# Optimization experiments

Measured on AMD Instinct MI355X. Metric: run time of the kernel, lower is better.

The kernel has to match this reference:

```python
import math
import jax, jax.numpy as jnp
from jax import lax

D_MODEL = 2048
BATCH = 1
SEQ = 16384
DEPTH = 4
DEC_BATCH = 8
DEC_SEQ = 64
PAST_LEN = 2048

CHUNK = 64
N_MIXERS = 3
ROPE_THETA = 10000.0
EPS = 1e-6

A_HD = 64
A_VD = 2 * A_HD
A_HEADS = D_MODEL // A_VD
A_W = A_HEADS * A_VD
Q_BLOCK = 128

R_DK = 256
R_HEADS = D_MODEL // R_DK
R_DV = 2 * R_DK
R_QK = R_HEADS * R_DK
R_V = R_HEADS * R_DV

M_CHUNK = 128
M_GROUPS = 8
M_W = 2 * D_MODEL
M_GD = M_W // M_GROUPS

N_A = (DEPTH + 2) // 3
N_B = (DEPTH + 1) // 3
N_C = DEPTH // 3


def rms_norm(x, w):
    xf = x.astype(jnp.float32)
    y = xf * lax.rsqrt(jnp.mean(xf * xf, axis=-1, keepdims=True) + EPS)
    return (y * w.astype(jnp.float32)).astype(x.dtype)


def rms_norm_plain(x):
    xf = x.astype(jnp.float32)
    return xf * lax.rsqrt(jnp.mean(xf * xf, axis=-1, keepdims=True) + EPS)


def split_heads(x, heads):
    return x.reshape(x.shape[:-1] + (heads, x.shape[-1] // heads))


def rope(x, pos):
    d = x.shape[-1]
    inv = ROPE_THETA ** (-jnp.arange(0, d, 2, dtype=jnp.float32) / d)
    ang = pos.astype(jnp.float32)[:, None] * inv[None, :]
    cos = jnp.cos(ang)[None, :, None, :]
    sin = jnp.sin(ang)[None, :, None, :]
    xf = x.astype(jnp.float32)
    x1, x2 = xf[..., : d // 2], xf[..., d // 2:]
    return jnp.concatenate([x1 * cos - x2 * sin, x2 * cos + x1 * sin], axis=-1).astype(x.dtype)


def diff_lambda(lq1, lk1, lq2, lk2, lam_init):
    f = lambda a: a.astype(jnp.float32)
    return jnp.exp(jnp.sum(f(lq1) * f(lk1))) - jnp.exp(jnp.sum(f(lq2) * f(lk2))) + lam_init


def diff_project(h, pos, w_in, q_gain, k_gain):
    z = h @ w_in
    q, k, v, g = jnp.split(z, 4, axis=-1)
    q = rope(rms_norm(split_heads(q, 2 * A_HEADS), q_gain), pos)
    k = rope(rms_norm(split_heads(k, 2 * A_HEADS), k_gain), pos)
    v = split_heads(v, A_HEADS)
    return q, k, v, g


def diff_attend(q, k, v, q_pos, k_pos, lam):
    b, t = q.shape[:2]
    s_len = k.shape[1]
    sc = jnp.einsum('bthd,bshd->bhts', q.astype(jnp.float32), k.astype(jnp.float32)) * (A_HD ** -0.5)
    visible = k_pos[None, :] < ((q_pos // CHUNK + 1) * CHUNK)[:, None]
    sc = jnp.where(visible[None, None], sc, -jnp.inf)
    p = jax.nn.softmax(sc, axis=-1).reshape(b, A_HEADS, 2, t, s_len)
    a = p[:, :, 0] - lam * p[:, :, 1]
    return jnp.einsum('bhts,bshe->bthe', a, v.astype(jnp.float32))


def diff_output(o, g, sub_gain, lam_init, w_out):
    o = rms_norm(o, sub_gain) * (1.0 - lam_init)
    o = o.reshape(o.shape[:2] + (A_W,)).astype(g.dtype) * jax.nn.silu(g)
    return o @ w_out


def diff_attn_prompt(h, pos, w_in, w_out, q_gain, k_gain, lam, lam_init, sub_gain):
    q, k, v, g = diff_project(h, pos, w_in, q_gain, k_gain)
    b, s = h.shape[:2]
    nb = s // Q_BLOCK
    qb = jnp.moveaxis(q.reshape(b, nb, Q_BLOCK, 2 * A_HEADS, A_HD), 1, 0)
    pb = pos.reshape(nb, Q_BLOCK)
    o = lax.map(lambda blk: diff_attend(blk[0], k, v, blk[1], pos, lam), (qb, pb))
    o = jnp.moveaxis(o, 0, 1).reshape(b, s, A_HEADS, A_VD)
    return diff_output(o, g, sub_gain, lam_init, w_out), k, v


def diff_attn_sample(h, pos, k_past, v_past, w_in, w_out, q_gain, k_gain, lam, lam_init, sub_gain):
    q, k, v, g = diff_project(h, pos, w_in, q_gain, k_gain)
    k_all = jnp.concatenate([k_past.astype(k.dtype), k], axis=1)
    v_all = jnp.concatenate([v_past.astype(v.dtype), v], axis=1)
    k_pos = jnp.arange(k_all.shape[1], dtype=jnp.int32)
    o = diff_attend(q, k_all, v_all, pos, k_pos, lam)
    return diff_output(o, g, sub_gain, lam_init, w_out), k, v


def ret_log_gamma():
    return jnp.log1p(-(2.0 ** (-5.0 - jnp.arange(R_HEADS, dtype=jnp.float32))))


def ret_project(h, pos, w_in):
    z = h @ w_in
    q, k, v, g = jnp.split(z, [R_QK, 2 * R_QK, 2 * R_QK + R_V], axis=-1)
    q = rope(split_heads(q, R_HEADS), pos)
    k = rope(split_heads(k, R_HEADS), pos) * (R_DK ** -0.5)
    v = split_heads(v, R_HEADS)
    return q, k, v, g


def retention_chunk(state, q, k, v):
    L = q.shape[1]
    lg = ret_log_gamma()
    idx = jnp.arange(L, dtype=jnp.float32)
    diff = idx[:, None] - idx[None, :]
    decay = jnp.where(diff >= 0, jnp.exp(lg[:, None, None] * jnp.maximum(diff, 0.0)), 0.0)
    qf, kf, vf = q.astype(jnp.float32), k.astype(jnp.float32), v.astype(jnp.float32)
    inner = jnp.einsum('bihd,bjhd->bhij', qf, kf) * decay[None]
    o = jnp.einsum('bhij,bjhe->bihe', inner, vf)
    cross_decay = jnp.exp(lg[None, :] * (idx[:, None] + 1.0))
    o = o + jnp.einsum('bihd,bhde->bihe', qf, state) * cross_decay[None, :, :, None]
    k_decay = jnp.exp(lg[:, None] * (L - 1.0 - idx[None, :]))
    new_state = state * jnp.exp(lg * L)[None, :, None, None] + jnp.einsum('bjhd,bjhe,hj->bhde', kf, vf, k_decay)
    return new_state, o


def ret_output(o, g, w_out):
    o = rms_norm_plain(o)
    o = o.reshape(o.shape[:2] + (R_V,)).astype(g.dtype) * jax.nn.silu(g)
    return o @ w_out


def retention_prompt(h, pos, w_in, w_out):
    q, k, v, g = ret_project(h, pos, w_in)
    b, s = h.shape[:2]
    nc = s // CHUNK
    to_chunks = lambda a: jnp.moveaxis(a.reshape((b, nc, CHUNK) + a.shape[2:]), 1, 0)
    s0 = jnp.zeros((b, R_HEADS, R_DK, R_DV), jnp.float32)
    s_fin, o = lax.scan(lambda st, xs: retention_chunk(st, xs[0], xs[1], xs[2]), s0,
                        (to_chunks(q), to_chunks(k), to_chunks(v)))
    o = jnp.moveaxis(o, 0, 1).reshape(b, s, R_HEADS, R_DV)
    return ret_output(o, g, w_out), s_fin


def retention_sample(h, pos, state, w_in, w_out):
    q, k, v, g = ret_project(h, pos, w_in)
    s_new, o = retention_chunk(state.astype(jnp.float32), q, k, v)
    return ret_output(o, g, w_out), s_new


def cmlp_branch(h, w_in, w_out, v_gain, w_s, b_s, chunk_len):
    z = h @ w_in
    u, v, g = jnp.split(z, 3, axis=-1)
    v = rms_norm(jax.nn.gelu(v), v_gain)
    b, s = h.shape[:2]
    nc = s // chunk_len
    vc = v.reshape(b, nc, chunk_len, M_GROUPS, M_GD)
    w = jnp.tril(w_s[:, :chunk_len, :chunk_len])
    mix = jnp.einsum('gij,bcjgd->bcigd', w, vc) + b_s[:, :chunk_len].T[None, None, :, :, None]
    y = jax.nn.gelu(u) * mix.reshape(b, s, M_W).astype(u.dtype) * jax.nn.silu(g)
    return y @ w_out, v


def setup_inputs(seed: int = 0) -> dict:
    key = jax.random.key(seed)
    ks = jax.random.split(key, 24)
    nrm = lambda k, shape, scale: jax.random.normal(k, shape, jnp.float32) * scale
    gain = lambda k, shape: 1.0 + 0.01 * jax.random.normal(k, shape, jnp.float32)
    return {
        "x_prompt": nrm(ks[0], (BATCH, SEQ, D_MODEL), 1.0),
        "x_sample": nrm(ks[1], (DEC_BATCH, DEC_SEQ, D_MODEL), 1.0),
        "cache_k_attn": nrm(ks[2], (N_A, DEC_BATCH, PAST_LEN, 2 * A_HEADS, A_HD), 1.0),
        "cache_v_attn": nrm(ks[3], (N_A, DEC_BATCH, PAST_LEN, A_HEADS, A_VD), 1.0),
        "state_ret": nrm(ks[4], (N_B, DEC_BATCH, R_HEADS, R_DK, R_DV), 0.1),
        "norm_w": gain(ks[5], (DEPTH, D_MODEL)),
        "a_w_in": nrm(ks[6], (N_A, D_MODEL, 4 * A_W), D_MODEL ** -0.5),
        "a_w_out": nrm(ks[7], (N_A, A_W, D_MODEL), A_W ** -0.5),
        "a_q_gain": gain(ks[8], (N_A, A_HD)),
        "a_k_gain": gain(ks[9], (N_A, A_HD)),
        "a_lam_q1": nrm(ks[10], (N_A, A_HD), 0.1),
        "a_lam_k1": nrm(ks[11], (N_A, A_HD), 0.1),
        "a_lam_q2": nrm(ks[12], (N_A, A_HD), 0.1),
        "a_lam_k2": nrm(ks[13], (N_A, A_HD), 0.1),
        "a_sub_gain": gain(ks[14], (N_A, A_VD)),
        "r_w_in": nrm(ks[15], (N_B, D_MODEL, 2 * R_QK + 2 * R_V), D_MODEL ** -0.5),
        "r_w_out": nrm(ks[16], (N_B, R_V, D_MODEL), R_V ** -0.5),
        "c_w_in": nrm(ks[17], (N_C, D_MODEL, 3 * M_W), D_MODEL ** -0.5),
        "c_w_out": nrm(ks[18], (N_C, M_W, D_MODEL), M_W ** -0.5),
        "c_v_gain": gain(ks[19], (N_C, M_W)),
        "c_w_s": nrm(ks[20], (N_C, M_GROUPS, M_CHUNK, M_CHUNK), M_CHUNK ** -0.5),
        "c_b_s": 1.0 + nrm(ks[21], (N_C, M_GROUPS, M_CHUNK), 0.1),
    }


def reference(x_prompt, x_sample, cache_k_attn, cache_v_attn, state_ret, norm_w,
              a_w_in, a_w_out, a_q_gain, a_k_gain, a_lam_q1, a_lam_k1, a_lam_q2, a_lam_k2, a_sub_gain,
              r_w_in, r_w_out, c_w_in, c_w_out, c_v_gain, c_w_s, c_b_s):
    hp, hs = x_prompt, x_sample
    s_len = x_prompt.shape[1]
    dec_len = x_sample.shape[1]
    past = cache_k_attn.shape[2]
    pos_p = jnp.arange(s_len, dtype=jnp.int32)
    pos_s = past + jnp.arange(dec_len, dtype=jnp.int32)

    kp_l, vp_l, ks_l, vs_l = [], [], [], []
    sp_l, ss_l, vm_l = [], [], []
    for i in range(DEPTH):
        kind = i % N_MIXERS
        j = i // N_MIXERS
        np_in = rms_norm(hp, norm_w[i])
        ns_in = rms_norm(hs, norm_w[i])
        if kind == 0:
            lam_init = 0.8 - 0.6 * math.exp(-0.3 * i)
            lam = diff_lambda(a_lam_q1[j], a_lam_k1[j], a_lam_q2[j], a_lam_k2[j], lam_init)
            yp, kp, vp = diff_attn_prompt(np_in, pos_p, a_w_in[j], a_w_out[j], a_q_gain[j], a_k_gain[j],
                                          lam, lam_init, a_sub_gain[j])
            ys, kn, vn = diff_attn_sample(ns_in, pos_s, cache_k_attn[j], cache_v_attn[j], a_w_in[j], a_w_out[j],
                                          a_q_gain[j], a_k_gain[j], lam, lam_init, a_sub_gain[j])
            kp_l.append(kp); vp_l.append(vp); ks_l.append(kn); vs_l.append(vn)
        elif kind == 1:
            yp, st_p = retention_prompt(np_in, pos_p, r_w_in[j], r_w_out[j])
            ys, st_s = retention_sample(ns_in, pos_s, state_ret[j], r_w_in[j], r_w_out[j])
            sp_l.append(st_p); ss_l.append(st_s)
        else:
            yp, _ = cmlp_branch(np_in, c_w_in[j], c_w_out[j], c_v_gain[j], c_w_s[j], c_b_s[j], M_CHUNK)
            ys, v_s = cmlp_branch(ns_in, c_w_in[j], c_w_out[j], c_v_gain[j], c_w_s[j], c_b_s[j], dec_len)
            vm_l.append(v_s)
        hp = hp + yp.astype(hp.dtype)
        hs = hs + ys.astype(hs.dtype)

    return (hp, hs, jnp.stack(kp_l), jnp.stack(vp_l), jnp.stack(ks_l), jnp.stack(vs_l),
            jnp.stack(sp_l), jnp.stack(ss_l), jnp.stack(vm_l))
```

## Files before the change

kernel.hip:

```cpp
#include <hip/hip_runtime.h>
#include <cstdio>
#include <cstdint>

__device__ __forceinline__ int lane_now() { int l; asm volatile("v_mbcnt_lo_u32_b32 %0, -1, 0\n\tv_mbcnt_hi_u32_b32 %0, -1, %0" : "=v"(l)); return l; }
namespace pg8 {
#define PG8_LAS __attribute__((address_space(3)))
typedef unsigned short bf16_t;
typedef short bf16x8 __attribute__((ext_vector_type(8)));
typedef float f32x4 __attribute__((ext_vector_type(4)));
typedef unsigned u32x4 __attribute__((ext_vector_type(4)));
constexpr int BM = 256, BK = 64, HALF = 128, HTB = HALF * BK * 2, STAGE_BYTES = 8 * HTB, NXCD = 8, WGM = 4;

__host__ __device__ __forceinline__ int lds_byte(int r, int c) { const int st = (r >> 4) * 2 + (c >> 5), rr = r & 15, cc = c & 31, ob = rr * 64 + cc * 2; return st * 1024 + (ob ^ (((ob >> 9) & 1) << 5)); }
__host__ __device__ __forceinline__ void stage_rc(int b, int& R, int& C) { const int st = b / 1024, sb = b % 1024, swz = sb ^ (((sb >> 9) & 1) << 5); R = (st >> 1) * 16 + swz / 64; C = (st & 1) * 32 + (swz % 64) / 2; }
__host__ __device__ __forceinline__ int perm32(int rho) { const int n = rho >> 4, i = rho & 15; return 8 * (i >> 2) + 4 * n + (i & 3); }

struct Unit { int pm, pn; const char* a; const char* b; };
struct GemmP { int lda, ldb, nt; };

struct StaticOrder {
    int nM, nN, nwg, G, c; const char* A; const char* B; size_t ta, tb;
    __host__ __device__ void init(int nM_, int nN_, int G_, int c_, const void* A_, const void* B_, int lda, int ldb) { nM = nM_; nN = nN_; nwg = nM * nN; G = G_; c = c_; A = (const char*)A_; B = (const char*)B_; ta = (size_t)BM * lda * 2; tb = (size_t)BM * ldb * 2; }
    __host__ __device__ bool next(int i, Unit& u) const {
        const long L = (long)i * G + c; if (L >= nwg) return false;
// ... 258 lines not shown
    return b;
}
__device__ __forceinline__ void xcd_barrier_complete(unsigned* bar, unsigned x, unsigned& nloc, unsigned& nx) {
    const unsigned G = gridDim.x * gridDim.y * gridDim.z;
    unsigned sum, cnt, mine, sp = 0u;
    for (;;) {
        sum = 0u; cnt = 0u; mine = 0u;
#pragma unroll
        for (unsigned j = 0; j < 16; ++j) { const unsigned c = xb_ld(&bar[XB_XCNT(j)]); sum += c; cnt += (c > 0u) ? 1u : 0u; mine = (j == x) ? c : mine; }
        if (sum == G) break;
        __builtin_amdgcn_s_sleep(1);
        if ((++sp & 255u) == 0u) { if (xb_ld(&bar[XB_TMO])) break; if (sp > XB_SPIN_CAP) { atomicAdd(&bar[XB_TMO], 1u); break; } }
    }
    nloc = mine > 0u ? mine : 1u; nx = cnt > 0u ? cnt : 1u;
}
__device__ __forceinline__ void xcd_barrier(const XcdBarrier& b, bool leader) {
    asm volatile("s_waitcnt vmcnt(0)" ::: "memory");
    __syncthreads();
    if (leader) {
        unsigned* bar = b.bar;
        __builtin_amdgcn_s_waitcnt(0);
        unsigned nloc = b.st[0], nx = b.st[1];
        if (nloc == 0u) { xcd_barrier_complete(bar, b.x, nloc, nx); b.st[0] = nloc; b.st[1] = nx; }
        const unsigned old = xb_add(&bar[XB_XSUB(b.x)], 1u);
        const unsigned gen = old / nloc;
        if (old + 1u == (gen + 1u) * nloc) {
            __builtin_amdgcn_fence(__ATOMIC_RELEASE, "agent");
            asm volatile("s_waitcnt vmcnt(0)" ::: "memory");
            const unsigned og = xb_add(&bar[XB_TOP], 1u);
            const unsigned tg = og / nx;
            if (og + 1u == (tg + 1u) * nx) xb_add(&bar[XB_TOPGEN], 1u);
            else XB_SPIN(xb_ld(&bar[XB_TOPGEN]) == tg, bar);
            __builtin_amdgcn_fence(__ATOMIC_ACQUIRE, "agent");
            xb_add(&bar[XB_XGEN(b.x)], 1u);
            asm volatile("s_waitcnt vmcnt(0)" ::: "memory");
        } else {
            XB_SPIN(xb_ld(&bar[XB_XGEN(b.x)]) == gen, bar);
            __builtin_amdgcn_fence(__ATOMIC_ACQUIRE, "agent");
            asm volatile("s_waitcnt vmcnt(0)" ::: "memory");
        }
    }
    __syncthreads();
}

constexpr int RING_OFF = 0, RING_BYTES = 139264;
constexpr int MISC_OFF = RING_BYTES;
constexpr int LDS_BYTES = 147456;
struct Args { const float* in[N_IN]; float* out; unsigned char* ws; int ph_lo, ph_hi; };
struct Frame {
    LAS unsigned char* lds; int tid, lane, wave, G, bid;
    const float* const* in; float* out; unsigned char* ws;
};

__device__ __forceinline__ void p0_transpose_item(const float* W, int K, int N, bf16* WT, LAS float* scr, int item, int lane, const float* ksc = nullptr) {
    const int nblk = N / 32, kb = item / nblk, nb = item % nblk, k0 = 64 * kb, n0 = 32 * nb;
    float w_[32];
#pragma unroll
    for (int i = 0; i < 32; ++i) w_[i] = NT_LOAD(W + (size_t)(k0 + 2 * i + (lane >> 5)) * N + n0 + (lane & 31));
#pragma unroll
    for (int i = 0; i < 32; ++i) { const int kk = 2 * i + (lane >> 5); scr[kk * 33 + (lane & 31)] = ksc ? w_[i] * ksc[k0 + kk] : w_[i]; }
    LDS_WAIT(); asm volatile("" ::: "memory");
    const int c = lane & 7;
#pragma unroll
    for (int j = 0; j < 4; ++j) { const int n = (lane >> 3) + 8 * j; const LAS float* s = scr + (8 * c) * 33 + n;
        v4u o; o.x = pk2(s[0 * 33], s[1 * 33]); o.y = pk2(s[2 * 33], s[3 * 33]); o.z = pk2(s[4 * 33], s[5 * 33]); o.w = pk2(s[6 * 33], s[7 * 33]);
        *(GAS v4u*)(WT + (size_t)(n0 + n) * K + k0 + 8 * c) = o; }
    LDS_WAIT(); asm volatile("" ::: "memory");
}
__device__ __forceinline__ void transpose_weight(Frame& F, const float* W, int K, int N, bf16* WT) {
    LAS float* scr = (LAS float*)(F.lds + RING_OFF + F.wave * 16384);
    const int gw = F.bid * NWAVES + F.wave, NGW = F.G * NWAVES, nitems = (K / 64) * (N / 32);
    for (int it = gw; it < nitems; it += NGW) p0_transpose_item(W, K, N, WT, scr, it, F.lane);
}
__device__ __forceinline__ void norm_rows(Frame& F, const float* src_p, const float* src_s, const float* w, bf16* XN) {
    const int gw = F.bid * NWAVES + F.wave, NGW = F.G * NWAVES;
    const GAS f32x4* wr = (const GAS f32x4*)w + F.lane;
    f32x4 nx[8];
    if (gw < MT) { const float* xrow = (gw < MP) ? src_p + (size_t)gw * DM : src_s + (size_t)(gw - MP) * DM;
#pragma unroll
        for (int j = 0; j < 8; ++j) nx[j] = __builtin_nontemporal_load((const f32x4*)(xrow) + F.lane + 64 * j); }
    for (int m = gw; m < MT; m += NGW) {
        f32x4 v[8]; float s = 0.f;
#pragma unroll
        for (int j = 0; j < 8; ++j) v[j] = nx[j];
        const int m2 = m + NGW;
        if (m2 < MT) { const float* xrow = (m2 < MP) ? src_p + (size_t)m2 * DM : src_s + (size_t)(m2 - MP) * DM;
#pragma unroll
            for (int j = 0; j < 8; ++j) nx[j] = __builtin_nontemporal_load((const f32x4*)(xrow) + F.lane + 64 * j); }
#pragma unroll
        for (int j = 0; j < 8; ++j) s += (v[j].x * v[j].x + v[j].y * v[j].y) + (v[j].z * v[j].z + v[j].w * v[j].w);
        const float rstd = 1.f / sqrtf(wave_sum(s) * (1.f / DM) + EPS);
        GAS v2u* o8 = (GAS v2u*)(XN + (size_t)m * DM) + F.lane;
#pragma unroll
        for (int j = 0; j < 8; ++j) { const f32x4 g = wr[64 * j]; v2u o; o.x = pk2(v[j].x * rstd * g.x, v[j].y * rstd * g.y); o.y = pk2(v[j].z * rstd * g.z, v[j].w * rstd * g.w); o8[64 * j] = o; }
    }
}
__device__ __forceinline__ void cache_cvt(Frame& F, const float* ck, const float* cv, bf16* KC, bf16* VC) {
    const size_t nvec = (size_t)NB * PAST * DM / 4;
    const size_t gt = (size_t)F.bid * NTHR + F.tid, NG = (size_t)F.G * NTHR;
    for (size_t i = gt; i < 2 * nvec; i += NG) {
        const bool isv = i >= nvec; const size_t e = (isv ? i - nvec : i) * 4;
        const size_t brow = e / DM, col = e % DM, b = brow / PAST, t = brow % PAST;
        const f32x4 x = *(const GAS f32x4*)((isv ? cv : ck) + e);
        v2u o; o.x = pk2(x.x, x.y); o.y = pk2(x.z, x.w);
        *(GAS v2u*)((isv ? VC : KC) + ((b * KCROWS + t) * DM + col)) = o;
    }
}
__device__ __forceinline__ int tw_chunks(int K, int N) { return (K / 64) * (N / 32) / 64; }
__device__ __forceinline__ void tw_run(Frame& F, const float* W, int K, int N, bf16* WT, int c, const float* ksc = nullptr) {
    LAS float* scr = (LAS float*)(F.lds + RING_OFF + F.wave * 16384);
#pragma unroll 1
    for (int i = 0; i < 8; ++i) p0_transpose_item(W, K, N, WT, scr, c * 64 + F.wave * 8 + i, F.lane, ksc);
}
constexpr int CC_CHUNKS = 2 * (NB * PAST * DM / 4) / 8192;
__device__ __forceinline__ void cc_run(Frame& F, const float* ck, const float* cv, bf16* KC, bf16* VC, int c) {
    const bool isv = c >= CC_CHUNKS / 2; const int brow0 = (isv ? c - CC_CHUNKS / 2 : c) * 16, b = brow0 / PAST, t0 = brow0 % PAST;
    const float* src = (isv ? cv : ck) + (size_t)brow0 * DM + F.tid * 4;
    bf16* dst = (isv ? VC : KC) + ((size_t)b * KCROWS + t0) * DM + F.tid * 4;
    f32x4 x[16];
#pragma unroll
    for (int k = 0; k < 16; ++k) x[k] = NT_LOAD((const f32x4*)(src + (size_t)k * DM));
#pragma unroll
    for (int k = 0; k < 16; ++k) { v2u o; o.x = pk2(x[k].x, x[k].y); o.y = pk2(x[k].z, x[k].w); *(GAS v2u*)(dst + (size_t)k * DM) = o; }
}
constexpr int TR_CHUNKS = MP * 128 / 8192;
__device__ __forceinline__ void tr_run(Frame& F, float* tab, int c) {
#pragma unroll 1
    for (int k = 0; k < 16; ++k) { const size_t e = (size_t)c * 8192 + k * NTHR + F.tid; float cs, sn; rope_cs((int)(e >> 7), (int)(e & 127), 128, cs, sn); tab[2 * e] = cs; tab[2 * e + 1] = sn; }
}
__device__ __forceinline__ int row_pos(int row) { return row < MP ? row : PAST + ((row - MP) & 63); }

struct EpiAIn {
    static constexpr int BMODE = 2;
    pg8::bf16_t *Qs, *KP, *VP, *KC, *VC, *GA; float *okp, *ovp, *oks, *ovs; const float* tab; const float* qg; const float* kg; const float* ssq;
    __device__ __forceinline__ void operator()(const pg8::f32x4 (&acc)[2][2][4][2], const pg8::Unit& u, int wr, int wc, int fr, int fq) const {
        { const int l_ = lane_now(); fr = l_ & 15; fq = l_ >> 4; }
        const int pn = u.pn, pm = u.pm, typ = pn >> 3, cl = ((pn & 7) * 4 + wc) * 64 + 8 * fq; float rs[2][4]; row_rstd(ssq, pm, wr, fr, fq, rs);
        float g1[8], g2[8];
        if (typ < 2) { const float* gp = (typ == 0 ? qg : kg) + 8 * fq; const pg8::f32x4 a = *(const pg8::f32x4*)gp, b = *(const pg8::f32x4*)(gp + 4), c = *(const pg8::f32x4*)(gp + 32), d = *(const pg8::f32x4*)(gp + 36);
#pragma unroll
            for (int e = 0; e < 4; ++e) { g1[e] = a[e]; g1[4 + e] = b[e]; g2[e] = c[e]; g2[4 + e] = d[e]; } }
#pragma unroll
        for (int ai = 0; ai < 2; ++ai)
#pragma unroll
          for (int mp = 0; mp < 2; ++mp) {
            pg8::f32x4 tq[4][4];
            if (typ < 2) {
#pragma unroll
                for (int m = 2 * mp; m < 2 * mp + 2; ++m) { const int i_ = ai * 128 + wr * 64 + m * 16 + fr; const int pos_ = pm < 64 ? pm * 256 + i_ : PAST + (i_ & 63); const float* tp_ = tab + ((size_t)pos_ * 32 + 8 * fq) * 2;
#pragma unroll
                    for (int q4 = 0; q4 < 4; ++q4) tq[m][q4] = *(const pg8::f32x4*)(tp_ + 4 * q4); } }
#pragma unroll
            for (int m = 2 * mp; m < 2 * mp + 2; ++m) {
                const int i = ai * 128 + wr * 64 + m * 16 + fr; const size_t row = (size_t)pm * 256 + i;
                float x1[8], x2[8];
#pragma unroll
                for (int e = 0; e < 4; ++e) { x1[e] = acc[ai][0][m][0][e] * rs[ai][m]; x1[4 + e] = acc[ai][0][m][1][e] * rs[ai][m]; x2[e] = acc[ai][1][m][0][e] * rs[ai][m]; x2[4 + e] = acc[ai][1][m][1][e] * rs[ai][m]; }
                size_t drow; pg8::bf16_t* dk; pg8::bf16_t* dv; float* fk; float* fv;
                if (pm < 64) { drow = row; dk = KP; dv = VP; fk = okp + row * DM; fv = ovp + row * DM; }
                else { const int s_ = (int)(row - MP); drow = (size_t)(s_ >> 6) * KCROWS + PAST + (s_ & 63); dk = KC; dv = VC; fk = oks + (size_t)s_ * DM; fv = ovs + (size_t)s_ * DM; }
                if (typ < 2) {
                    float ss = 0.f;
#pragma unroll
                    for (int k = 0; k < 8; ++k) ss += x1[k] * x1[k] + x2[k] * x2[k];
                    ss += __shfl_xor(ss, 16); ss += __shfl_xor(ss, 32);
// ... 436 lines not shown
        }
        { const v4u kv = *(const v4u*)(KVX + ((size_t)h * 512 + dv) * 256 + dk0);
          const float x[8] = {bflo(kv.x), bfhi(kv.x), bflo(kv.y), bfhi(kv.y), bflo(kv.z), bfhi(kv.z), bflo(kv.w), bfhi(kv.w)};
#pragma unroll
          for (int k = 0; k < 8; ++k) NT_STORE((S[k] + x[k]) * g256, osp + ((size_t)h * 256 + dk0 + k) * 512 + dv); }
    }
    for (int c = gt; c < NB * 8 * 512 * 32; c += F.G * NTHR) {
        const int dv = c & 511, dk0 = ((c >> 9) & 31) * 8, h = (c >> 14) & 7, b = c >> 17; const float g64 = exp2f(64.f * ret_lg2(h));
        const float* si = state_in + (((size_t)b * 8 + h) * 256 + dk0) * 512 + dv; float* so = oss + (((size_t)b * 8 + h) * 256 + dk0) * 512 + dv;
        const v4u kv = *(const v4u*)(KVX + ((size_t)((1 + b) * 8 + h) * 512 + dv) * 256 + dk0);
        const float x[8] = {bflo(kv.x), bfhi(kv.x), bflo(kv.y), bfhi(kv.y), bflo(kv.z), bfhi(kv.z), bflo(kv.w), bfhi(kv.w)}; float s0[8];
#pragma unroll
        for (int k = 0; k < 8; ++k) s0[k] = NT_LOAD(si + (size_t)k * 512);
        v4u w; w.x = pk2(s0[0], s0[1]); w.y = pk2(s0[2], s0[3]); w.z = pk2(s0[4], s0[5]); w.w = pk2(s0[6], s0[7]);
        *(v4u*)(VS + ((size_t)((64 + b) * 8 + h) * 512 + dv) * 512 + 256 + dk0) = w;
#pragma unroll
        for (int k = 0; k < 8; ++k) NT_STORE((s0[k] + x[k]) * g64, so + (size_t)k * 512);
    }
}
__device__ __forceinline__ void ret_zero_pad(Frame& F, bf16* VS, bf16* KT) {
    const size_t gt = (size_t)F.bid * NTHR + F.tid, NG = (size_t)F.G * NTHR, n = (size_t)NB * 8 * 512 * 24, n2 = (size_t)NB * 8 * 256 * 24;
    for (size_t i = gt; i < n; i += NG) { const size_t rowi = i / 24, c = i % 24; *(v4u*)(VS + ((size_t)64 * 8 * 512 + rowi) * 512 + 64 + c * 8) = (v4u){0u, 0u, 0u, 0u}; }
    for (size_t i = gt; i < n2; i += NG) { const size_t rowi = i / 24, c = i % 24; *(v4u*)(KT + ((size_t)64 * 8 * 256 + rowi) * 256 + 64 + c * 8) = (v4u){0u, 0u, 0u, 0u}; }
}
__device__ __forceinline__ void ret_table(Frame& F, float* tab) {
    const size_t gt = (size_t)F.bid * NTHR + F.tid, NG = (size_t)F.G * NTHR;
    for (size_t e = gt; e < (size_t)MP * 128; e += NG) { float c, s; rope_cs((int)(e >> 7), (int)(e & 127), 128, c, s); tab[2 * e] = c; tab[2 * e + 1] = s; }
}
__device__ __forceinline__ void r_out(Frame& F, bf16* O, const bf16* RG) {
    const int gw = F.bid * NWAVES + F.wave, NGW = F.G * NWAVES, lane = F.lane;
    constexpr int U = 6;
    for (int it0 = gw; it0 < MT * 8; it0 += U * NGW) {
        v4u o4[U], g4[U]; size_t off[U]; bool ok[U];
#pragma unroll
        for (int j = 0; j < U; ++j) { const int it = it0 + j * NGW; ok[j] = it < MT * 8; const int itc = ok[j] ? it : gw; off[j] = (size_t)(itc >> 3) * 4096 + (itc & 7) * 512 + lane * 8;
            o4[j] = *(const v4u*)(O + off[j]); g4[j] = NT_LOAD((const v4u*)(RG + off[j])); }
#pragma unroll
        for (int j = 0; j < U; ++j) {
            float o[8] = {bflo(o4[j].x), bfhi(o4[j].x), bflo(o4[j].y), bfhi(o4[j].y), bflo(o4[j].z), bfhi(o4[j].z), bflo(o4[j].w), bfhi(o4[j].w)};
            const float g[8] = {bflo(g4[j].x), bfhi(g4[j].x), bflo(g4[j].y), bfhi(g4[j].y), bflo(g4[j].z), bfhi(g4[j].z), bflo(g4[j].w), bfhi(g4[j].w)};
            float ss = 0.f;
#pragma unroll
            for (int k = 0; k < 8; ++k) ss += o[k] * o[k];
            const float rstd = 1.f / sqrtf(wave_sum(ss) * (1.f / 512.f) + EPS);
#pragma unroll
            for (int k = 0; k < 8; ++k) o[k] = o[k] * rstd * silu_f(g[k]);
            v4u w; w.x = pk2(o[0], o[1]); w.y = pk2(o[2], o[3]); w.z = pk2(o[4], o[5]); w.w = pk2(o[6], o[7]);
            if (ok[j]) *(v4u*)(O + off[j]) = w;
        }
    }
}
struct EpiCIn {
    static constexpr int BMODE = 0;
    pg8::bf16_t* GU; pg8::bf16_t* GVT; pg8::bf16_t* SG; pg8::bf16_t* GVS; float* SSQ; const float* ssq;
    __device__ __forceinline__ void operator()(const pg8::f32x4 (&acc)[2][2][4][2], const pg8::Unit& u, int wr, int wc, int fr, int fq) const {
        { const int l_ = lane_now(); fr = l_ & 15; fq = l_ >> 4; }
        const int pn = u.pn, pm = u.pm, typ = pn >> 4, pt = pn & 15; float rs[2][4]; row_rstd(ssq, pm, wr, fr, fq, rs);
#pragma unroll
        for (int ai = 0; ai < 2; ++ai)
#pragma unroll
            for (int m = 0; m < 4; ++m) {
                const int i = ai * 128 + wr * 64 + m * 16 + fr; const size_t row = (size_t)pm * 256 + i; float ss = 0.f;
#pragma unroll
                for (int bj = 0; bj < 2; ++bj)
#pragma unroll
                    for (int n = 0; n < 2; ++n) { const int c = pt * 256 + bj * 128 + wc * 32 + n * 16 + 4 * fq; const pg8::f32x4 x = acc[ai][bj][m][n] * rs[ai][m]; float y[4];
                        if (typ == 2) {
#pragma unroll
                            for (int e = 0; e < 4; ++e) y[e] = silu_f(x[e]);
                            v2u w; w.x = pk2(y[0], y[1]); w.y = pk2(y[2], y[3]); *(v2u*)(SG + row * 4096 + c) = w;
                        } else {
#pragma unroll
                            for (int e = 0; e < 4; ++e) y[e] = gelu_tanh_f(x[e]);
                            v2u w; w.x = pk2(y[0], y[1]); w.y = pk2(y[2], y[3]);
                            if (typ == 0) *(v2u*)(GU + row * 4096 + c) = w;
                            else { ss += (y[0] * y[0] + y[1] * y[1]) + (y[2] * y[2] + y[3] * y[3]);
                                pg8::bf16_t* t = GVT + ((size_t)pm * 4096 + c) * 256 + i;
                                t[0] = (pg8::bf16_t)(w.x & 0xffffu); t[256] = (pg8::bf16_t)(w.x >> 16); t[512] = (pg8::bf16_t)(w.y & 0xffffu); t[768] = (pg8::bf16_t)(w.y >> 16);
                                if (pm >= 64) *(v2u*)(GVS + (row - MP) * 4096 + c) = w; } } }
                if (typ == 1) { ss += __shfl_xor(ss, 16); ss += __shfl_xor(ss, 32); if (fq == 0) SSQ[row * 64 + pt * 4 + wc] = ss; }
                if (m & 1) asm volatile("" ::: "memory");
            }
    }
};
__device__ __forceinline__ void c_prep(Frame& F, const float* SSQ, const float* wsin, const float* vgain, const bf16* GVS, bf16* Wm, float* ovm) {
    LAS float* rs = (LAS float*)(F.lds + RING_OFF);
    const int tid = F.tid;
    for (int it = F.bid; it < 66 * 8; it += F.G) {
        const int J = it >> 3, g = it & 7;
        __syncthreads();
        if (tid < 256) { const float* p = SSQ + ((size_t)J * 256 + tid) * 64; float s = 0.f;
#pragma unroll
            for (int k = 0; k < 16; ++k) { const f32x4 x = *(const f32x4*)(p + 4 * k); s += (x.x + x.y) + (x.z + x.w); }
            rs[tid] = 1.f / sqrtf(s * (1.f / 4096.f) + EPS); }
        __syncthreads();
        bf16* wm = Wm + (size_t)(J * 8 + g) * 65536; const int sh = J < 64 ? 7 : 6, cm = (1 << sh) - 1;
        for (int eb = tid; eb < 8192; eb += 4 * NTHR) {
            f32x4 wa[4], wb[4];
#pragma unroll
            for (int q = 0; q < 4; ++q) { const int e8 = eb + q * NTHR, i = e8 >> 5, j0 = (e8 & 31) * 8, il = i & cm, jl0 = j0 & cm; const bool on = (i >> sh) == (j0 >> sh) && jl0 <= il;
                const float* wr_ = wsin + ((size_t)g * 128 + (on ? il : 0)) * 128 + (on ? jl0 : 0); wa[q] = *(const f32x4*)wr_; wb[q] = *(const f32x4*)(wr_ + 4); }
#pragma unroll
            for (int q = 0; q < 4; ++q) { const int e8 = eb + q * NTHR, i = e8 >> 5, j0 = (e8 & 31) * 8, il = i & cm, jl0 = j0 & cm; const bool on = (i >> sh) == (j0 >> sh) && jl0 <= il; float y[8];
                const float wv[8] = {wa[q].x, wa[q].y, wa[q].z, wa[q].w, wb[q].x, wb[q].y, wb[q].z, wb[q].w};
#pragma unroll
                for (int k = 0; k < 8; ++k) y[k] = (on && jl0 + k <= il) ? wv[k] * rs[j0 + k] : 0.f;
                v4u w; w.x = pk2(y[0], y[1]); w.y = pk2(y[2], y[3]); w.z = pk2(y[4], y[5]); w.w = pk2(y[6], y[7]);
                *(v4u*)(wm + i * 256 + j0) = w; } }
    }
    const int gw = F.bid * NWAVES + F.wave, NGW = F.G * NWAVES, lane = F.lane;
    for (int r = gw; r < MS; r += NGW) {
        const float rstd = 1.f / sqrtf(wave_sum(SSQ[((size_t)MP + r) * 64 + lane]) * (1.f / 4096.f) + EPS);
        v4u vr[8]; f32x4 gar[8], gbr[8];
#pragma unroll
        for (int k = 0; k < 8; ++k) { const int col = k * 512 + lane * 8; vr[k] = *(const v4u*)(GVS + (size_t)r * 4096 + col); gar[k] = *(const f32x4*)(vgain + col); gbr[k] = *(const f32x4*)(vgain + col + 4); }
#pragma unroll
        for (int k = 0; k < 8; ++k) { const int col = k * 512 + lane * 8; const v4u v4 = vr[k];
            const f32x4 ga = gar[k], gb = gbr[k];
            float* o = ovm + (size_t)r * 4096 + col;
            *(f32x4*)o = (f32x4){bflo(v4.x) * rstd * ga.x, bfhi(v4.x) * rstd * ga.y, bflo(v4.y) * rstd * ga.z, bfhi(v4.y) * rstd * ga.w};
            *(f32x4*)(o + 4) = (f32x4){bflo(v4.z) * rstd * gb.x, bfhi(v4.z) * rstd * gb.y, bflo(v4.w) * rstd * gb.z, bfhi(v4.w) * rstd * gb.w}; }
    }
}
struct CMixOrder {
    int G, c; const char* Wm; const char* GVT;
    __device__ __forceinline__ bool next(int i, pg8::Unit& u) const { const int L = i * G + c; if (L >= 66 * 16) return false; const int J = L >> 4, nt = L & 15;
        u.pm = J; u.pn = nt; u.a = Wm + ((size_t)(J * 8 + (nt >> 1)) * 65536) * 2; u.b = GVT + (((size_t)J * 4096 + nt * 256) * 256) * 2; return true; }
    __device__ __forceinline__ void a_ready(const pg8::Unit&) const {}
    __device__ __forceinline__ void done(const pg8::Unit&) const {}
};
struct EpiCMix {
    static constexpr int BMODE = 1;
    pg8::bf16_t* GU; const pg8::bf16_t* SG; const float* vgain; const float* bs;
    __device__ __forceinline__ void operator()(const pg8::f32x4 (&acc)[2][2][4][2], const pg8::Unit& u, int wr, int wc, int fr, int fq) const {
        { const int l_ = lane_now(); fr = l_ & 15; fq = l_ >> 4; }
        const int J = u.pm, nt = u.pn, g = nt >> 1, cm = J < 64 ? 127 : 63;
#pragma unroll
        for (int bj = 0; bj < 2; ++bj) { const int c0 = nt * 256 + bj * 128 + wc * 32 + 8 * fq; const f32x4 ga = *(const f32x4*)(vgain + c0), gb = *(const f32x4*)(vgain + c0 + 4);
            const float gn[8] = {ga.x, ga.y, ga.z, ga.w, gb.x, gb.y, gb.z, gb.w};
#pragma unroll
            for (int ai = 0; ai < 2; ++ai)
#pragma unroll
                for (int m = 0; m < 4; ++m) { const int i = ai * 128 + wr * 64 + m * 16 + fr; const size_t off = ((size_t)J * 256 + i) * 4096 + c0; const float b = bs[g * 128 + (i & cm)];
                    const v4u u4 = *(const v4u*)(GU + off), s4 = NT_LOAD((const v4u*)(SG + off)); const pg8::f32x4 v0 = acc[ai][bj][m][0], v1 = acc[ai][bj][m][1];
                    const float mx[8] = {v0[0], v0[1], v0[2], v0[3], v1[0], v1[1], v1[2], v1[3]};
                    const float uu[8] = {bflo(u4.x), bfhi(u4.x), bflo(u4.y), bfhi(u4.y), bflo(u4.z), bfhi(u4.z), bflo(u4.w), bfhi(u4.w)};
                    const float sg[8] = {bflo(s4.x), bfhi(s4.x), bflo(s4.y), bfhi(s4.y), bflo(s4.z), bfhi(s4.z), bflo(s4.w), bfhi(s4.w)}; float y[8];
#pragma unroll
                    for (int k = 0; k < 8; ++k) y[k] = uu[k] * (mx[k] * gn[k] + b) * sg[k];
                    v4u w; w.x = pk2(y[0], y[1]); w.y = pk2(y[2], y[3]); w.z = pk2(y[4], y[5]); w.w = pk2(y[6], y[7]);
                    *(v4u*)(GU + off) = w; } }
    }
};
__device__ __forceinline__ float diff_lambda(const float* q1, const float* k1, const float* q2, const float* k2, float lam_init) {
    float a = 0.f, b = 0.f;
    for (int i = 0; i < 64; ++i) { a += q1[i] * k1[i]; b += q2[i] * k2[i]; }
    return expf(a) - expf(b) + lam_init;
}

constexpr int N_PHASES = 21;
__global__ void __launch_bounds__(NTHR, 2) mega(Args args) {
    extern __shared__ __attribute__((aligned(16))) unsigned char lds[];
    Frame F;
    F.lds = (LAS unsigned char*)lds; F.tid = threadIdx.x; F.lane = F.tid & 63; F.wave = __builtin_amdgcn_readfirstlane(F.tid >> 6); F.G = gridDim.x; F.bid = blockIdx.x;
    F.in = args.in; F.out = args.out; F.ws = args.ws;
    unsigned char* ws = args.ws; float* out = args.out;
    bf16* W_AIN[2] = {(bf16*)(ws + WS_WAIN0), (bf16*)(ws + WS_WAIN1)}; bf16* W_AOUT[2] = {(bf16*)(ws + WS_WAOUT0), (bf16*)(ws + WS_WAOUT1)};
    bf16* W_RIN = (bf16*)(ws + WS_WRIN); bf16* W_ROUT = (bf16*)(ws + WS_WROUT); bf16* W_CIN = (bf16*)(ws + WS_WCIN); bf16* W_COUT = (bf16*)(ws + WS_WCOUT);
    bf16* XN0 = (bf16*)(ws + WS_XN0); bf16* HB = (bf16*)(ws + WS_HB); float* SSQ2 = (float*)(ws + WS_SSQ2);
    bf16* Qs = (bf16*)(ws + WS_QS); bf16* KP = (bf16*)(ws + WS_KP); bf16* VP = (bf16*)(ws + WS_VP); bf16* KC = (bf16*)(ws + WS_KC); bf16* VC = (bf16*)(ws + WS_VC); bf16* AO_A = (bf16*)(ws + WS_AOA);
    bf16* KT = (bf16*)(ws + WS_KT); bf16* RG = (bf16*)(ws + WS_RG); bf16* QP = (bf16*)(ws + WS_QP); bf16* KN = (bf16*)(ws + WS_KN); bf16* VS = (bf16*)(ws + WS_VS); bf16* ORET = (bf16*)(ws + WS_ORET);
    bf16* GU = (bf16*)(ws + WS_GU); bf16* SG = (bf16*)(ws + WS_SG); bf16* GVT = (bf16*)(ws + WS_GVT); bf16* WM = (bf16*)(ws + WS_WM); float* SSQ = (float*)(ws + WS_SSQ); bf16* GVS = (bf16*)(ws + WS_GVS); float* TABR = (float*)(ws + WS_TABR); bf16* KVX = (bf16*)(ws + WS_KVX); float* TABA = (float*)(ws + WS_TABA); bf16* GA = (bf16*)(ws + WS_GA);
    const int lo = args.ph_lo, hi = args.ph_hi;
    volatile LAS unsigned* MISC = (volatile LAS unsigned*)(F.lds + MISC_OFF);
    for (int u = F.tid; u < (LDS_BYTES - MISC_OFF) / 4; u += NTHR) ((LAS unsigned*)(F.lds + MISC_OFF))[u] = 0u;
    __syncthreads();
    XcdBarrier bar = xcd_barrier_post((unsigned*)(ws + WS_CTL) + 4096, MISC + 8);
#define IN(k) (lo <= (k) && (k) < hi)
#define PH_ENTER() do { int t_ = F.wave * 64 + lane_now(); F.tid = t_; F.lane = t_ & 63; } while (0)
    volatile LAS int* DRW = (volatile LAS int*)(F.lds + MISC_OFF + 64);
    unsigned* DCTR = (unsigned*)(ws + WS_CTL) + 8192;
#define DRAIN(ph, total, BODY) do { PH_ENTER(); unsigned tk_ = 0u; if (F.tid == 0) tk_ = atomicAdd(DCTR + 64 * (ph), 1u); for (;;) { __syncthreads(); if (F.tid == 0) DRW[0] = (int)tk_; __syncthreads(); const int c_ = DRW[0]; if (c_ >= (total)) break; \
        if (F.tid == 0) tk_ = atomicAdd(DCTR + 64 * (ph), 1u);     \
        BODY } } while (0)
#define SEAM(k) do { if (IN(k) && IN((k) + 1)) xcd_barrier(bar, F.wave == 0 && lane_now() == 0); } while (0)

#define GEMM_STORE(Aptr, Wptr, NN, KK, Optr) do { pg8::GemmP g{KK, KK, (KK) / 64}; pg8::StaticOrder S; S.init(MT / 256, (NN) / 256, F.G, F.bid, Aptr, Wptr, KK, KK); pg8::EpiStoreBf16 E{(pg8::bf16_t*)(Optr), NN}; \
        pg8::gemm_phase<pg8::EpiStoreBf16, pg8::StaticOrder>(F.lds + RING_OFF, g, S, E, F.tid); } while (0)
#define GEMM_RESIDB(MODE_, Aptr, Wptr, KK) do { pg8::GemmP g{KK, KK, (KK) / 64}; pg8::StaticOrder S; S.init(MT / 256, DM / 256, F.G, F.bid, Aptr, Wptr, KK, KK); \
        pg8::EpiResidB<MODE_> E{args.in[I_XP], args.in[I_XS], (pg8::bf16_t*)HB, out, SSQ2}; pg8::gemm_phase<pg8::EpiResidB<MODE_>, pg8::StaticOrder>(F.lds + RING_OFF, g, S, E, F.tid); } while (0)

    PH_ENTER(); if (IN(0)) {
        transpose_weight(F, args.in[I_AWIN], 2048, 8192, W_AIN[0]); attn_table(F, TABA);
        norm_rows(F, args.in[I_XP], args.in[I_XS], args.in[I_NW], XN0);
    }
    SEAM(0);
#define GEMM_AIN(Aptr, Wptr, J_, SSQP) do { pg8::GemmP g{2048, 2048, 32}; pg8::StaticOrder S; S.init(MT / 256, 32, F.G, F.bid, Aptr, Wptr, 2048, 2048); \
        EpiAIn E{Qs, KP, VP, KC, VC, GA, out + O_KP + (size_t)(J_) * MP * DM, out + O_VP + (size_t)(J_) * MP * DM, out + O_KS + (size_t)(J_) * MS * DM, out + O_VS + (size_t)(J_) * MS * DM, TABA, args.in[I_AQG] + 64 * (J_), args.in[I_AKG] + 64 * (J_), SSQP}; \
        pg8::gemm_phase<EpiAIn, pg8::StaticOrder>(F.lds + RING_OFF, g, S, E, F.tid); } while (0)
    PH_ENTER(); if (IN(1)) { GEMM_AIN(XN0, W_AIN[0], 0, (const float*)nullptr);
        const int n0 = CC_CHUNKS, n1 = n0 + tw_chunks(2048, 2048), n2 = n1 + TR_CHUNKS;
        DRAIN(1, n2, if (c_ < n0) cc_run(F, args.in[I_CK], args.in[I_CV], KC, VC, c_); else if (c_ < n1) tw_run(F, args.in[I_AWOUT], 2048, 2048, W_AOUT[0], c_ - n0); else tr_run(F, TABR, c_ - n1);); }
    SEAM(1);
    PH_ENTER(); if (IN(3)) { const float li = 0.8f - 0.6f * expf(-0.3f * 0.f); const float lam = diff_lambda(args.in[I_LQ1], args.in[I_LK1], args.in[I_LQ2], args.in[I_LK2], li);
        attn_fast(F, Qs, KP, VP, KC, VC, GA, AO_A, lam, 1.f - li, args.in[I_ASG]); }
    SEAM(3);
    PH_ENTER(); if (IN(4)) { GEMM_RESIDB(0, AO_A, W_AOUT[0], 2048);
        const int n0 = tw_chunks(2048, 12288), n1 = n0 + tw_chunks(4096, 2048);
        DRAIN(4, n1, if (c_ < n0) tw_run(F, args.in[I_RWIN], 2048, 12288, W_RIN, c_, args.in[I_NW] + DM); else tw_run(F, args.in[I_RWOUT], 4096, 2048, W_ROUT, c_ - n0);); }
    if (IN(4) && IN(6)) xcd_barrier(bar, F.wave == 0 && lane_now() == 0);
    PH_ENTER(); if (IN(6)) { ret_zero_pad(F, VS, KT);
        PH_ENTER(); pg8::GemmP g{2048, 2048, 32}; pg8::StaticOrder S; S.init(MT / 256, 48, F.G, F.bid, HB, W_RIN, 2048, 2048); EpiRet E{QP, KN, KT, VS, RG, TABR, SSQ2};
        pg8::gemm_phase<EpiRet, pg8::StaticOrder>(F.lds + RING_OFF, g, S, E, F.tid); }
    SEAM(6);
    PH_ENTER(); if (IN(7)) { { pg8::GemmP g{4096, 2048, 4}; RetQKOrder S{F.G, F.bid, (const char*)QP, (const char*)KN}; EpiRetQK E{QP}; pg8::gemm_phase<EpiRetQK, RetQKOrder>(F.lds + RING_OFF, g, S, E, F.tid); }
        PH_ENTER(); { pg8::GemmP g{512, 256, 4}; RetKVOrder S{F.G, F.bid, (const char*)VS, (const char*)KT}; EpiRetKV E{VS, KVX}; pg8::gemm_phase<EpiRetKV, RetKVOrder>(F.lds + RING_OFF, g, S, E, F.tid); }
        xcd_barrier(bar, F.wave == 0 && lane_now() == 0);
        PH_ENTER(); ret_scan(F, VS, KVX, args.in[I_SR], out + O_SP, out + O_SS); }
    SEAM(7);
    PH_ENTER(); if (IN(8)) { pg8::GemmP g{4096, 512, 8}; RetOOrder S{F.G, F.bid, (const char*)QP, (const char*)VS}; EpiRetO E{ORET}; pg8::gemm_phase<EpiRetO, RetOOrder>(F.lds + RING_OFF, g, S, E, F.tid); }
    SEAM(8);
    PH_ENTER(); if (IN(9)) r_out(F, ORET, RG);
    SEAM(9);
    PH_ENTER(); if (IN(10)) { GEMM_RESIDB(1, ORET, W_ROUT, 4096);
        const int n0 = tw_chunks(2048, 12288), n1 = n0 + tw_chunks(4096, 2048), n2 = n1 + tw_chunks(2048, 8192), n3 = n2 + tw_chunks(2048, 2048);
        DRAIN(10, n3, if (c_ < n0) tw_run(F, args.in[I_CWIN], 2048, 12288, W_CIN, c_, args.in[I_NW] + 2 * DM); else if (c_ < n1) tw_run(F, args.in[I_CWOUT], 4096, 2048, W_COUT, c_ - n0);
                      else if (c_ < n2) tw_run(F, args.in[I_AWIN] + (size_t)2048 * 8192, 2048, 8192, W_AIN[1], c_ - n1, args.in[I_NW] + 3 * DM); else tw_run(F, args.in[I_AWOUT] + (size_t)2048 * 2048, 2048, 2048, W_AOUT[1], c_ - n2);); }
    if (IN(10) && IN(12)) xcd_barrier(bar, F.wave == 0 && lane_now() == 0);
    PH_ENTER(); if (IN(12)) { pg8::GemmP g{2048, 2048, 32}; pg8::StaticOrder S; S.init(MT / 256, 48, F.G, F.bid, HB, W_CIN, 2048, 2048); EpiCIn E{GU, GVT, SG, GVS, SSQ, SSQ2};
        pg8::gemm_phase<EpiCIn, pg8::StaticOrder>(F.lds + RING_OFF, g, S, E, F.tid); }
    SEAM(12);
    PH_ENTER(); if (IN(13)) c_prep(F, SSQ, args.in[I_CWS], args.in[I_CVG], GVS, WM, out + O_VM);
    SEAM(13);
    PH_ENTER(); if (IN(14)) { pg8::GemmP g{256, 256, 4}; CMixOrder S{F.G, F.bid, (const char*)WM, (const char*)GVT}; EpiCMix E{GU, SG, args.in[I_CVG], args.in[I_CBS]}; pg8::gemm_phase<EpiCMix, CMixOrder>(F.lds + RING_OFF, g, S, E, F.tid); }
    SEAM(14);
    PH_ENTER(); if (IN(15)) { GEMM_RESIDB(1, GU, W_COUT, 4096);
        DRAIN(15, CC_CHUNKS, cc_run(F, args.in[I_CK] + (size_t)NB * PAST * DM, args.in[I_CV] + (size_t)NB * PAST * DM, KC, VC, c_);); }
    if (IN(15) && IN(17)) xcd_barrier(bar, F.wave == 0 && lane_now() == 0);
    PH_ENTER(); if (IN(17)) GEMM_AIN(HB, W_AIN[1], 1, (const float*)SSQ2);
    SEAM(17);
    PH_ENTER(); if (IN(19)) { const float li = 0.8f - 0.6f * expf(-0.3f * 3.f); const float lam = diff_lambda(args.in[I_LQ1] + 64, args.in[I_LK1] + 64, args.in[I_LQ2] + 64, args.in[I_LK2] + 64, li);
        attn_fast(F, Qs, KP, VP, KC, VC, GA, AO_A, lam, 1.f - li, args.in[I_ASG] + 128); }
    SEAM(19);
    PH_ENTER(); if (IN(20)) GEMM_RESIDB(2, AO_A, W_AOUT[1], 2048);
#undef IN
#undef SEAM
}

extern "C" void kernel_launch(void* const* d_in, const int* in_sizes, int n_in, void* d_out, int out_size, void* d_ws, size_t ws_size, hipStream_t stream) {
    static int grid = 0;
    if (grid == 0) {
        if (n_in != N_IN || (size_t)out_size != O_END || ws_size < WS_END) { fprintf(stderr, "kernel_launch: unexpected shapes: n_in %d out %d ws %zu (need %zu)\n", n_in, out_size, ws_size, (size_t)WS_END); grid = -1; return; }
        int dev = 0, cus = 0;
        if (hipGetDevice(&dev) != hipSuccess || hipDeviceGetAttribute(&cus, hipDeviceAttributeMultiprocessorCount, dev) != hipSuccess) { grid = -1; return; }
        if (hipFuncSetAttribute((const void*)mega, hipFuncAttributeMaxDynamicSharedMemorySize, LDS_BYTES) != hipSuccess) { fprintf(stderr, "kernel_launch: hipFuncSetAttribute failed\n"); grid = -1; return; }
        int per_cu = 0;
        if (hipOccupancyMaxActiveBlocksPerMultiprocessor(&per_cu, (const void*)mega, NTHR, LDS_BYTES) != hipSuccess || per_cu < 1) { fprintf(stderr, "kernel_launch: occupancy query: %d workgroups per CU\n", per_cu); grid = -1; return; }
        (void)hipGetLastError();
        grid = cus;
    }
    if (grid < 0) return;
    Args a{};
    for (int i = 0; i < N_IN; ++i) a.in[i] = (const float*)d_in[i];
    a.out = (float*)d_out; a.ws = (unsigned char*)d_ws;
    (void)hipMemsetAsync((char*)d_ws + WS_CTL, 0, CTL_ZERO_BYTES, stream);
    a.ph_lo = 0; a.ph_hi = N_PHASES;
    hipLaunchKernelGGL(mega, dim3(grid), dim3(NTHR), LDS_BYTES, stream, a);
}
```

Before: 8.013 ms.

## Interleave cMLP u and gate weight columns to fuse SiLU gate into in-projection epilogue

Permutes the transposed cMLP input weight columns so that each 256-wide output tile holds 128 u columns next to their matching 128 gate columns. The in-projection epilogue can then compute gelu(u)*silu(g) directly and write a single gated GU tensor, so the separate SG buffer write and its later read in the spatial-mix epilogue go away. This saves a full M x 4096 bf16 write and read, at the cost of a more irregular column mapping in the weight transpose and a changed rounding point, since u is now multiplied by the gate before the mix step.

```diff
diff --git a/kernel.hip b/kernel.hip
--- a/kernel.hip
+++ b/kernel.hip
@@ -334,7 +334,8 @@
     const float* const* in; float* out; unsigned char* ws;
 };
 
-__device__ __forceinline__ void p0_transpose_item(const float* W, int K, int N, bf16* WT, LAS float* scr, int item, int lane, const float* ksc = nullptr) {
+__device__ __forceinline__ int cmlp_col(int n) { return n < 4096 ? (n >> 7) * 256 + (n & 127) : n < 8192 ? n + 4096 : ((n - 8192) >> 7) * 256 + 128 + (n & 127); }
+__device__ __forceinline__ void p0_transpose_item(const float* W, int K, int N, bf16* WT, LAS float* scr, int item, int lane, const float* ksc = nullptr, bool cperm = false) {
     const int nblk = N / 32, kb = item / nblk, nb = item % nblk, k0 = 64 * kb, n0 = 32 * nb;
     float w_[32];
 #pragma unroll
@@ -346,7 +347,7 @@
 #pragma unroll
     for (int j = 0; j < 4; ++j) { const int n = (lane >> 3) + 8 * j; const LAS float* s = scr + (8 * c) * 33 + n;
         v4u o; o.x = pk2(s[0 * 33], s[1 * 33]); o.y = pk2(s[2 * 33], s[3 * 33]); o.z = pk2(s[4 * 33], s[5 * 33]); o.w = pk2(s[6 * 33], s[7 * 33]);
-        *(GAS v4u*)(WT + (size_t)(n0 + n) * K + k0 + 8 * c) = o; }
+        *(GAS v4u*)(WT + (size_t)((cperm ? cmlp_col(n0) : n0) + n) * K + k0 + 8 * c) = o; }
     LDS_WAIT(); asm volatile("" ::: "memory");
 }
 __device__ __forceinline__ void transpose_weight(Frame& F, const float* W, int K, int N, bf16* WT) {
@@ -389,10 +390,10 @@
     }
 }
 __device__ __forceinline__ int tw_chunks(int K, int N) { return (K / 64) * (N / 32) / 64; }
-__device__ __forceinline__ void tw_run(Frame& F, const float* W, int K, int N, bf16* WT, int c, const float* ksc = nullptr) {
+__device__ __forceinline__ void tw_run(Frame& F, const float* W, int K, int N, bf16* WT, int c, const float* ksc = nullptr, bool cperm = false) {
     LAS float* scr = (LAS float*)(F.lds + RING_OFF + F.wave * 16384);
 #pragma unroll 1
-    for (int i = 0; i < 8; ++i) p0_transpose_item(W, K, N, WT, scr, c * 64 + F.wave * 8 + i, F.lane, ksc);
+    for (int i = 0; i < 8; ++i) p0_transpose_item(W, K, N, WT, scr, c * 64 + F.wave * 8 + i, F.lane, ksc, cperm);
 }
 constexpr int CC_CHUNKS = 2 * (NB * PAST * DM / 4) / 8192;
 __device__ __forceinline__ void cc_run(Frame& F, const float* ck, const float* cv, bf16* KC, bf16* VC, int c) {
@@ -935,33 +936,35 @@
 }
 struct EpiCIn {
     static constexpr int BMODE = 0;
-    pg8::bf16_t* GU; pg8::bf16_t* GVT; pg8::bf16_t* SG; pg8::bf16_t* GVS; float* SSQ; const float* ssq;
+    pg8::bf16_t* GU; pg8::bf16_t* GVT; pg8::bf16_t* GVS; float* SSQ; const float* ssq;
     __device__ __forceinline__ void operator()(const pg8::f32x4 (&acc)[2][2][4][2], const pg8::Unit& u, int wr, int wc, int fr, int fq) const {
         { const int l_ = lane_now(); fr = l_ & 15; fq = l_ >> 4; }
-        const int pn = u.pn, pm = u.pm, typ = pn >> 4, pt = pn & 15; float rs[2][4]; row_rstd(ssq, pm, wr, fr, fq, rs);
+        const int pn = u.pn, pm = u.pm; const bool isv = pn >= 32; const int pt = isv ? pn - 32 : pn; float rs[2][4]; row_rstd(ssq, pm, wr, fr, fq, rs);
 #pragma unroll
         for (int ai = 0; ai < 2; ++ai)
 #pragma unroll
             for (int m = 0; m < 4; ++m) {
                 const int i = ai * 128 + wr * 64 + m * 16 + fr; const size_t row = (size_t)pm * 256 + i; float ss = 0.f;
-#pragma unroll
-                for (int bj = 0; bj < 2; ++bj)
-#pragma unroll
-                    for (int n = 0; n < 2; ++n) { const int c = pt * 256 + bj * 128 + wc * 32 + n * 16 + 4 * fq; const pg8::f32x4 x = acc[ai][bj][m][n] * rs[ai][m]; float y[4];
-                        if (typ == 2) {
-#pragma unroll
-                            for (int e = 0; e < 4; ++e) y[e] = silu_f(x[e]);
-                            v2u w; w.x = pk2(y[0], y[1]); w.y = pk2(y[2], y[3]); *(v2u*)(SG + row * 4096 + c) = w;
-                        } else {
+                if (!isv) {
+#pragma unroll
+                    for (int n = 0; n < 2; ++n) { const int c = pt * 128 + wc * 32 + n * 16 + 4 * fq; const pg8::f32x4 xu = acc[ai][0][m][n] * rs[ai][m], xg = acc[ai][1][m][n] * rs[ai][m]; float y[4];
+#pragma unroll
+                        for (int e = 0; e < 4; ++e) y[e] = gelu_tanh_f(xu[e]) * silu_f(xg[e]);
+                        v2u w; w.x = pk2(y[0], y[1]); w.y = pk2(y[2], y[3]); *(v2u*)(GU + row * 4096 + c) = w; }
+                } else {
+#pragma unroll
+                    for (int bj = 0; bj < 2; ++bj)
+#pragma unroll
+                        for (int n = 0; n < 2; ++n) { const int c = pt * 256 + bj * 128 + wc * 32 + n * 16 + 4 * fq; const pg8::f32x4 x = acc[ai][bj][m][n] * rs[ai][m]; float y[4];
 #pragma unroll
                             for (int e = 0; e < 4; ++e) y[e] = gelu_tanh_f(x[e]);
                             v2u w; w.x = pk2(y[0], y[1]); w.y = pk2(y[2], y[3]);
-                            if (typ == 0) *(v2u*)(GU + row * 4096 + c) = w;
-                            else { ss += (y[0] * y[0] + y[1] * y[1]) + (y[2] * y[2] + y[3] * y[3]);
-                                pg8::bf16_t* t = GVT + ((size_t)pm * 4096 + c) * 256 + i;
-                                t[0] = (pg8::bf16_t)(w.x & 0xffffu); t[256] = (pg8::bf16_t)(w.x >> 16); t[512] = (pg8::bf16_t)(w.y & 0xffffu); t[768] = (pg8::bf16_t)(w.y >> 16);
-                                if (pm >= 64) *(v2u*)(GVS + (row - MP) * 4096 + c) = w; } } }
-                if (typ == 1) { ss += __shfl_xor(ss, 16); ss += __shfl_xor(ss, 32); if (fq == 0) SSQ[row * 64 + pt * 4 + wc] = ss; }
+                            ss += (y[0] * y[0] + y[1] * y[1]) + (y[2] * y[2] + y[3] * y[3]);
+                            pg8::bf16_t* t = GVT + ((size_t)pm * 4096 + c) * 256 + i;
+                            t[0] = (pg8::bf16_t)(w.x & 0xffffu); t[256] = (pg8::bf16_t)(w.x >> 16); t[512] = (pg8::bf16_t)(w.y & 0xffffu); t[768] = (pg8::bf16_t)(w.y >> 16);
+                            if (pm >= 64) *(v2u*)(GVS + (row - MP) * 4096 + c) = w; }
+                    ss += __shfl_xor(ss, 16); ss += __shfl_xor(ss, 32); if (fq == 0) SSQ[row * 64 + pt * 4 + wc] = ss;
+                }
                 if (m & 1) asm volatile("" ::: "memory");
             }
     }
@@ -1014,7 +1017,7 @@
 };
 struct EpiCMix {
     static constexpr int BMODE = 1;
-    pg8::bf16_t* GU; const pg8::bf16_t* SG; const float* vgain; const float* bs;
+    pg8::bf16_t* GU; const float* vgain; const float* bs;
     __device__ __forceinline__ void operator()(const pg8::f32x4 (&acc)[2][2][4][2], const pg8::Unit& u, int wr, int wc, int fr, int fq) const {
         { const int l_ = lane_now(); fr = l_ & 15; fq = l_ >> 4; }
         const int J = u.pm, nt = u.pn, g = nt >> 1, cm = J < 64 ? 127 : 63;
@@ -1025,12 +1028,12 @@
             for (int ai = 0; ai < 2; ++ai)
 #pragma unroll
                 for (int m = 0; m < 4; ++m) { const int i = ai * 128 + wr * 64 + m * 16 + fr; const size_t off = ((size_t)J * 256 + i) * 4096 + c0; const float b = bs[g * 128 + (i & cm)];
-                    const v4u u4 = *(const v4u*)(GU + off), s4 = NT_LOAD((const v4u*)(SG + off)); const pg8::f32x4 v0 = acc[ai][bj][m][0], v1 = acc[ai][bj][m][1];
+                    const v4u u4 = *(const v4u*)(GU + off); const pg8::f32x4 v0 = acc[ai][bj][m][0], v1 = acc[ai][bj][m][1];
                     const float mx[8] = {v0[0], v0[1], v0[2], v0[3], v1[0], v1[1], v1[2], v1[3]};
                     const float uu[8] = {bflo(u4.x), bfhi(u4.x), bflo(u4.y), bfhi(u4.y), bflo(u4.z), bfhi(u4.z), bflo(u4.w), bfhi(u4.w)};
-                    const float sg[8] = {bflo(s4.x), bfhi(s4.x), bflo(s4.y), bfhi(s4.y), bflo(s4.z), bfhi(s4.z), bflo(s4.w), bfhi(s4.w)}; float y[8];
-#pragma unroll
-                    for (int k = 0; k < 8; ++k) y[k] = uu[k] * (mx[k] * gn[k] + b) * sg[k];
+                    float y[8];
+#pragma unroll
+                    for (int k = 0; k < 8; ++k) y[k] = uu[k] * (mx[k] * gn[k] + b);
                     v4u w; w.x = pk2(y[0], y[1]); w.y = pk2(y[2], y[3]); w.z = pk2(y[4], y[5]); w.w = pk2(y[6], y[7]);
                     *(v4u*)(GU + off) = w; } }
     }
@@ -1107,15 +1110,15 @@
     SEAM(9);
     PH_ENTER(); if (IN(10)) { GEMM_RESIDB(1, ORET, W_ROUT, 4096);
         const int n0 = tw_chunks(2048, 12288), n1 = n0 + tw_chunks(4096, 2048), n2 = n1 + tw_chunks(2048, 8192), n3 = n2 + tw_chunks(2048, 2048);
-        DRAIN(10, n3, if (c_ < n0) tw_run(F, args.in[I_CWIN], 2048, 12288, W_CIN, c_, args.in[I_NW] + 2 * DM); else if (c_ < n1) tw_run(F, args.in[I_CWOUT], 4096, 2048, W_COUT, c_ - n0);
+        DRAIN(10, n3, if (c_ < n0) tw_run(F, args.in[I_CWIN], 2048, 12288, W_CIN, c_, args.in[I_NW] + 2 * DM, true); else if (c_ < n1) tw_run(F, args.in[I_CWOUT], 4096, 2048, W_COUT, c_ - n0);
                       else if (c_ < n2) tw_run(F, args.in[I_AWIN] + (size_t)2048 * 8192, 2048, 8192, W_AIN[1], c_ - n1, args.in[I_NW] + 3 * DM); else tw_run(F, args.in[I_AWOUT] + (size_t)2048 * 2048, 2048, 2048, W_AOUT[1], c_ - n2);); }
     if (IN(10) && IN(12)) xcd_barrier(bar, F.wave == 0 && lane_now() == 0);
-    PH_ENTER(); if (IN(12)) { pg8::GemmP g{2048, 2048, 32}; pg8::StaticOrder S; S.init(MT / 256, 48, F.G, F.bid, HB, W_CIN, 2048, 2048); EpiCIn E{GU, GVT, SG, GVS, SSQ, SSQ2};
+    PH_ENTER(); if (IN(12)) { pg8::GemmP g{2048, 2048, 32}; pg8::StaticOrder S; S.init(MT / 256, 48, F.G, F.bid, HB, W_CIN, 2048, 2048); EpiCIn E{GU, GVT, GVS, SSQ, SSQ2};
         pg8::gemm_phase<EpiCIn, pg8::StaticOrder>(F.lds + RING_OFF, g, S, E, F.tid); }
     SEAM(12);
     PH_ENTER(); if (IN(13)) c_prep(F, SSQ, args.in[I_CWS], args.in[I_CVG], GVS, WM, out + O_VM);
     SEAM(13);
-    PH_ENTER(); if (IN(14)) { pg8::GemmP g{256, 256, 4}; CMixOrder S{F.G, F.bid, (const char*)WM, (const char*)GVT}; EpiCMix E{GU, SG, args.in[I_CVG], args.in[I_CBS]}; pg8::gemm_phase<EpiCMix, CMixOrder>(F.lds + RING_OFF, g, S, E, F.tid); }
+    PH_ENTER(); if (IN(14)) { pg8::GemmP g{256, 256, 4}; CMixOrder S{F.G, F.bid, (const char*)WM, (const char*)GVT}; EpiCMix E{GU, args.in[I_CVG], args.in[I_CBS]}; pg8::gemm_phase<EpiCMix, CMixOrder>(F.lds + RING_OFF, g, S, E, F.tid); }
     SEAM(14);
     PH_ENTER(); if (IN(15)) { GEMM_RESIDB(1, GU, W_COUT, 4096);
         DRAIN(15, CC_CHUNKS, cc_run(F, args.in[I_CK] + (size_t)NB * PAST * DM, args.in[I_CV] + (size_t)NB * PAST * DM, KC, VC, c_);); }
```

Result: no change. 7.940 ms (-0.9%).
